# Performance work log

Hardware: AMD Instinct MI355X
Metric: run time of the kernel (lower is better)

The kernel has to match this reference:

```python
import math
import jax, jax.numpy as jnp
from jax import lax
import numpy as np

D_MODEL = 1024
BATCH = 2
SEQ = 8192
DEPTH = 1
DEC_BATCH = 128
DEC_SEQ = 4
PAST_LEN = 2048
PAGE_SIZE = 128

H_M = 4
DH_M = 128
W_M = H_M * DH_M
CHUNK = 64
F_BIAS_LO = 3.0
F_BIAS_HI = 6.0
H_D = 4
DQK_D = 64
DV_D = 2 * DQK_D
W_D = H_D * DV_D
Q_BLOCK = 128
D_FF = 2816
CONV_W = 3
EPS = 1e-6
IN_SIZES = (W_M, W_M, W_M, W_M, 2 * H_M, H_D * 2 * DQK_D, H_D * 2 * DQK_D, W_D, D_MODEL, D_MODEL)
D_IN = 4 * W_M + 2 * H_M + 2 * H_D * 2 * DQK_D + W_D + 2 * D_MODEL


def rms_norm(x, g):
    xf = x.astype(jnp.float32)
    y = xf * lax.rsqrt(jnp.mean(xf * xf, axis=-1, keepdims=True) + EPS)
    return (y * g.astype(jnp.float32)).astype(x.dtype)


def adaln_terms(c, w_ada, b_ada):
    ada = jnp.einsum('bd,de->be', c, w_ada) + b_ada
    return jnp.split(ada[:, None, :], 6, axis=-1)


def split_columns(z):
    offsets = np.cumsum(np.array(IN_SIZES))[:-1].tolist()
    return jnp.split(z, offsets, axis=-1)


def chunk_len(t):
    return CHUNK if t % CHUNK == 0 else t


def mlstm_scan(q, k, v, i_raw, logf, C0, n0, m0):
    B, T, H, Dh = q.shape
    L = chunk_len(T)
    nc = T // L

    def to_chunks(a):
        return jnp.moveaxis(a.reshape((B, nc, L) + a.shape[2:]), 1, 0)

    causal = jnp.tril(jnp.ones((L, L), dtype=bool))[None, :, :, None]

    def step(carry, blk):
        C, n, m = carry
        qb, kb, vb, ib, fb = blk
        F = jnp.cumsum(fb, axis=1)
        a = ib - F
        m_t = F + jnp.maximum(m[:, None, :], lax.cummax(a, axis=1))
        logD = jnp.where(causal, F[:, :, None, :] + a[:, None, :, :] - m_t[:, :, None, :], -jnp.inf)
        s = jnp.einsum('bthd,bshd->btsh', qb, kb) * jnp.exp(logD)
        inter = jnp.exp(F + m[:, None, :] - m_t)
        num = jnp.einsum('btsh,bshv->bthv', s, vb) + inter[..., None] * jnp.einsum('bhvd,bthd->bthv', C, qb)
        den = jnp.sum(s, axis=2) + inter * jnp.einsum('bhd,bthd->bth', n, qb)
        h = num / jnp.maximum(jnp.abs(den), jnp.exp(-m_t))[..., None]
        m_end = m_t[:, -1]
        F_end = F[:, -1]
        w_end = jnp.exp(F_end[:, None, :] + a - m_end[:, None, :])
        decay = jnp.exp(F_end + m - m_end)
        C_new = decay[..., None, None] * C + jnp.einsum('bsh,bshv,bshd->bhvd', w_end, vb, kb)
        n_new = decay[..., None] * n + jnp.einsum('bsh,bshd->bhd', w_end, kb)
        return (C_new, n_new, m_end), h

    blocks = (to_chunks(q), to_chunks(k), to_chunks(v), to_chunks(i_raw), to_chunks(logf))
    (C, n, m), hs = lax.scan(step, (C0, n0, m0), blocks)
    return jnp.moveaxis(hs, 0, 1).reshape(B, T, H, Dh), C, n, m


def mlstm_branch(mq, mk, mv, mo, mif, b_if, g_norm, C0, n0, m0):
    B, T, _ = mq.shape
    f32 = jnp.float32
    q = mq.astype(f32).reshape(B, T, H_M, DH_M)
    k = mk.astype(f32).reshape(B, T, H_M, DH_M) * (DH_M ** -0.5)
    v = mv.astype(f32).reshape(B, T, H_M, DH_M)
    gates = mif.astype(f32) + b_if.astype(f32)
    i_raw = gates[..., :H_M]
    logf = jax.nn.log_sigmoid(gates[..., H_M:])
    h, C, n, m = mlstm_scan(q, k, v, i_raw, logf, C0.astype(f32), n0.astype(f32), m0.astype(f32))
    h = rms_norm(h, g_norm.reshape(H_M, DH_M)).astype(mq.dtype)
    out = jax.nn.sigmoid(mo) * h.reshape(B, T, W_M)
    return out, C, n, m


def diff_attend(q1, q2, k1, k2, v, mask, lam):
    scale = DQK_D ** -0.5
    s1 = jnp.einsum('bqhd,bkhd->bhqk', q1, k1).astype(jnp.float32) * scale
    s2 = jnp.einsum('bqhd,bkhd->bhqk', q2, k2).astype(jnp.float32) * scale
    s1 = jnp.where(mask, s1, -jnp.inf)
    s2 = jnp.where(mask, s2, -jnp.inf)
    a = jax.nn.softmax(s1, axis=-1) - lam * jax.nn.softmax(s2, axis=-1)
    return jnp.einsum('bhqk,bkhv->bqhv', a.astype(v.dtype), v)


def diff_branch(dq, dk, dv, lq1, lk1, lq2, lk2, g_norm, lam_init, past_k, past_v):
    B, T, _ = dq.shape
    f32 = jnp.float32
    q = dq.reshape(B, T, H_D, 2 * DQK_D)
    k_rows = dk.reshape(B, T, H_D, 2 * DQK_D)
    v_rows = dv.reshape(B, T, H_D, DV_D)
    lam = (jnp.exp(jnp.sum(lq1.astype(f32) * lk1.astype(f32)))
           - jnp.exp(jnp.sum(lq2.astype(f32) * lk2.astype(f32))) + lam_init)
    q1, q2 = q[..., :DQK_D], q[..., DQK_D:]
    if past_k is None:
        k1, k2 = k_rows[..., :DQK_D], k_rows[..., DQK_D:]
        nb = T // Q_BLOCK
        key_pos = jnp.arange(T)

        def block(args):
            bi, qb1, qb2 = args
            q_pos = bi * Q_BLOCK + jnp.arange(Q_BLOCK)
            return diff_attend(qb1, qb2, k1, k2, v_rows, key_pos[None, :] <= q_pos[:, None], lam)

        def to_blocks(a):
            return jnp.moveaxis(a.reshape(B, nb, Q_BLOCK, H_D, DQK_D), 1, 0)

        o = lax.map(block, (jnp.arange(nb), to_blocks(q1), to_blocks(q2)))
        o = jnp.moveaxis(o, 0, 1).reshape(B, T, H_D, DV_D)
    else:
        past_len = past_k.shape[1]
        k_all = jnp.concatenate([past_k.astype(k_rows.dtype), k_rows], axis=1)
        v_all = jnp.concatenate([past_v.astype(v_rows.dtype), v_rows], axis=1)
        mask = jnp.arange(past_len + T)[None, :] <= past_len + jnp.arange(T)[:, None]
        o = diff_attend(q1, q2, k_all[..., :DQK_D], k_all[..., DQK_D:], v_all, mask, lam)
    o = rms_norm(o, g_norm.reshape(H_D, DV_D)) * (1.0 - lam_init)
    return o.reshape(B, T, W_D), k_rows, v_rows


def conv_ffn(h, w_up, conv_w, conv_b, w_down, conv_state):
    T = h.shape[1]
    u = jnp.einsum('btd,df->btf', h, w_up)
    a, b = u[..., :D_FF], u[..., D_FF:]
    a_ext = jnp.concatenate([conv_state.astype(a.dtype), a], axis=1)
    conv = conv_b
    for j in range(CONV_W):
        conv = conv + conv_w[j] * a_ext[:, j:j + T]
    out = jnp.einsum('btf,fd->btd', jax.nn.gelu(conv, approximate=True) * b, w_down)
    return out, a_ext[:, -(CONV_W - 1):]


def layer_forward(x, c, p, lam_init, past_k, past_v, C0, n0, m0, conv0):
    shift1, scale1, gate1, shift2, scale2, gate2 = adaln_terms(c, p['w_ada'], p['b_ada'])
    h = rms_norm(x, p['g_pre_mix']) * (1.0 + scale1) + shift1
    z = jnp.einsum('btd,de->bte', h, p['w_in'])
    mq, mk, mv, mo, mif, dq, dk, dv, gm, gd = split_columns(z)
    hm, C, n, m = mlstm_branch(mq, mk, mv, mo, mif, p['b_if'], p['g_mlstm'], C0, n0, m0)
    hd, k_rows, v_rows = diff_branch(dq, dk, dv, p['lq1'], p['lk1'], p['lq2'], p['lk2'],
                                     p['g_diff'], lam_init, past_k, past_v)
    merged = (jax.nn.sigmoid(gm) * jnp.einsum('btw,wd->btd', hm, p['w_proj_m'])
              + jax.nn.sigmoid(gd) * jnp.einsum('btw,wd->btd', hd, p['w_proj_d']))
    y = jnp.einsum('btd,de->bte', merged, p['w_out'])
    x = x + gate1 * rms_norm(y, p['g_post_mix'])
    h2 = rms_norm(x, p['g_pre_ffn']) * (1.0 + scale2) + shift2
    f, conv_new = conv_ffn(h2, p['w_up'], p['conv_w'], p['conv_b'], p['w_down'], conv0)
    x = x + gate2 * rms_norm(f, p['g_post_ffn'])
    return x, k_rows, v_rows, C, n, m, conv_new


def setup_inputs(seed: int = 0) -> dict:
    key = jax.random.key(seed)
    ks = jax.random.split(key, 40)
    n_pages = PAST_LEN // PAGE_SIZE
    n_used = DEC_BATCH * n_pages
    n_pool = (n_used * 5) // 4

    def nrm(k, shape, scale=1.0):
        return scale * jax.random.normal(k, shape, jnp.float32)

    def gain(k, shape):
        return 1.0 + 0.05 * jax.random.normal(k, shape, jnp.float32)

    page_table = jax.random.permutation(ks[6], n_pool)[:n_used].reshape(DEC_BATCH, n_pages).astype(jnp.int32)
    f_bias = jnp.broadcast_to(jnp.linspace(F_BIAS_LO, F_BIAS_HI, H_M, dtype=jnp.float32), (DEPTH, H_M))
    b_if = jnp.concatenate([nrm(ks[16], (DEPTH, H_M), 0.1), f_bias + nrm(ks[17], (DEPTH, H_M), 0.1)], axis=-1)
    return {
        'x_prompt': nrm(ks[0], (BATCH, SEQ, D_MODEL)),
        'x_sample': nrm(ks[1], (DEC_BATCH, DEC_SEQ, D_MODEL)),
        'c_prompt': nrm(ks[2], (BATCH, D_MODEL)),
        'c_sample': nrm(ks[3], (DEC_BATCH, D_MODEL)),
        'cache_k': nrm(ks[4], (DEPTH, n_pool, PAGE_SIZE, H_D, 2 * DQK_D)),
        'cache_v': nrm(ks[5], (DEPTH, n_pool, PAGE_SIZE, H_D, DV_D)),
        'page_table': page_table,
        'state_C': nrm(ks[7], (DEPTH, DEC_BATCH, H_M, DH_M, DH_M), 0.1),
        'state_n': nrm(ks[8], (DEPTH, DEC_BATCH, H_M, DH_M), 0.1),
        'state_m': jax.random.uniform(ks[9], (DEPTH, DEC_BATCH, H_M), jnp.float32, 0.0, 4.0),
        'state_conv': nrm(ks[10], (DEPTH, DEC_BATCH, CONV_W - 1, D_FF)),
        'w_ada': nrm(ks[11], (DEPTH, D_MODEL, 6 * D_MODEL), 0.5 * D_MODEL ** -0.5),
        'b_ada': nrm(ks[12], (DEPTH, 6 * D_MODEL), 0.01),
        'g_pre_mix': gain(ks[13], (DEPTH, D_MODEL)),
        'g_post_mix': gain(ks[14], (DEPTH, D_MODEL)),
        'w_in': nrm(ks[15], (DEPTH, D_MODEL, D_IN), D_MODEL ** -0.5),
        'b_if': b_if,
        'g_mlstm': gain(ks[18], (DEPTH, W_M)),
        'lambda_q1': nrm(ks[19], (DEPTH, DQK_D), 0.1),
        'lambda_k1': nrm(ks[20], (DEPTH, DQK_D), 0.1),
        'lambda_q2': nrm(ks[21], (DEPTH, DQK_D), 0.1),
        'lambda_k2': nrm(ks[22], (DEPTH, DQK_D), 0.1),
        'g_diff': gain(ks[23], (DEPTH, W_D)),
        'w_proj_m': nrm(ks[24], (DEPTH, W_M, D_MODEL), W_M ** -0.5),
        'w_proj_d': nrm(ks[25], (DEPTH, W_D, D_MODEL), W_D ** -0.5),
        'w_out': nrm(ks[26], (DEPTH, D_MODEL, D_MODEL), D_MODEL ** -0.5),
        'g_pre_ffn': gain(ks[27], (DEPTH, D_MODEL)),
        'g_post_ffn': gain(ks[28], (DEPTH, D_MODEL)),
        'w_up': nrm(ks[29], (DEPTH, D_MODEL, 2 * D_FF), D_MODEL ** -0.5),
        'conv_w': nrm(ks[30], (DEPTH, CONV_W, D_FF), CONV_W ** -0.5),
        'conv_b': nrm(ks[31], (DEPTH, D_FF), 0.01),
        'w_down': nrm(ks[32], (DEPTH, D_FF, D_MODEL), D_FF ** -0.5),
    }


def reference(x_prompt, x_sample, c_prompt, c_sample, cache_k, cache_v, page_table,
              state_C, state_n, state_m, state_conv, w_ada, b_ada, g_pre_mix, g_post_mix,
              w_in, b_if, g_mlstm, lambda_q1, lambda_k1, lambda_q2, lambda_k2, g_diff,
              w_proj_m, w_proj_d, w_out, g_pre_ffn, g_post_ffn, w_up, conv_w, conv_b, w_down):
    f32 = jnp.float32
    B = x_prompt.shape[0]
    n_seq, n_pages = page_table.shape
    page = cache_k.shape[2]
    xp, xs = x_prompt, x_sample
# ... rest of the reference not shown
```

## Files before the change

kernel.hip:

```cpp
#include <hip/hip_runtime.h>
#include <cstdio>
#include <cstdint>

#define LAS __attribute__((address_space(3)))
#define GAS __attribute__((address_space(1)))
typedef unsigned short bf16_t;
typedef short bf16x8 __attribute__((ext_vector_type(8)));
typedef short s16x4 __attribute__((ext_vector_type(4)));
typedef short v4i16_t __attribute__((ext_vector_type(4)));
typedef float f32x2 __attribute__((ext_vector_type(2)));
typedef float f32x4 __attribute__((ext_vector_type(4)));
typedef float f32x16 __attribute__((ext_vector_type(16)));
typedef unsigned u32x2 __attribute__((ext_vector_type(2)));
typedef unsigned u32x4 __attribute__((ext_vector_type(4)));
typedef __bf16 bf16x2_t __attribute__((ext_vector_type(2)));
typedef GAS unsigned gu32;

constexpr int DM = 1024, TP = 8192, MP = 16384, MS = 512, MT = MP + MS;
constexpr int NSEQ = 128, TS = 4, NPAGES = 16, PAGE = 128, PAST = 2048;
constexpr int DIN = 5640, ZP = 5632, DFF = 2816;
constexpr int ZQ = 0, ZK = 512, ZV = 1024, ZO = 1536, ZDQ = 2048, ZDK = 2560, ZDV = 3072, ZGM = 3584, ZGD = 4608;
constexpr float EPS = 1e-6f, LAM_INIT = 0.2f, LOG2E = 1.4426950408889634f;
constexpr float QSCALE = 0.125f * LOG2E;
constexpr float KSCALE = 0.08838834764831845f;
// ... 495 lines not shown
}
__device__ __forceinline__ void smlstm_unit(const Frame& F, int u) {
    const int n = u >> 2, h = u & 3, tid = F.tid, lane = F.lane, wid = F.wave;
    const int mrow = MP + 4 * n;
    LAS float* qs = (LAS float*)F.lds; LAS float* ks = qs + 512; LAS float* vs = ks + 512; LAS float* numI = vs + 512; LAS float* Sm = numI + 512; LAS float* nq = Sm + 16; LAS float* red = nq + 4;
    { const int t = tid >> 7, d = tid & 127; const bf16_t* z = FP_Z + (size_t)(mrow + t) * ZP + h * 128 + d;
      qs[tid] = bf2f(z[ZQ]); ks[tid] = bf2f(z[ZK]); vs[tid] = bf2f(z[ZV]); }
    LAS float* gl = red + 8;
    const float m0 = FP_state_m[n * 4 + h];
    if (tid < 4) { float cum = 0.f, am = -INFINITY, at = 0.f;
      for (int t = 0; t <= tid; ++t) { cum += FP_LF[(size_t)(mrow + t) * 4 + h]; at = FP_IG[(size_t)(mrow + t) * 4 + h] - cum; am = fmaxf(am, at); }
      const float mxv = fmaxf(m0, am);
      gl[tid] = cum; gl[4 + tid] = at; gl[8 + tid] = mxv; gl[12 + tid] = __expf(m0 - mxv); gl[16 + tid] = cum + mxv; }
    WG_BAR();
    const float m_end = gl[19], Fend = gl[3], decay = __expf(Fend + m0 - m_end);
    const float wend0 = __expf(Fend + gl[4] - m_end), wend1 = __expf(Fend + gl[5] - m_end), wend2 = __expf(Fend + gl[6] - m_end), wend3 = __expf(Fend + gl[7] - m_end);
#pragma unroll
    for (int k = 0; k < 2; ++k) { const int pid = 2 * wid + k, t = pid >> 2, s = pid & 3;
        float d = qs[t * 128 + lane] * ks[s * 128 + lane] + qs[t * 128 + 64 + lane] * ks[s * 128 + 64 + lane]; d = wave_sum(d);
        if (lane == 0) Sm[pid] = (s <= t) ? d * __expf(gl[4 + s] - gl[8 + t]) : 0.f; }
    if (wid < 4) { const float* n0 = FP_state_n + (size_t)u * 128; float d = n0[lane] * qs[wid * 128 + lane] + n0[64 + lane] * qs[wid * 128 + 64 + lane]; d = wave_sum(d); if (lane == 0) nq[wid] = d; }
    { const int vrow = tid >> 2, dq = tid & 3;
      const float* c0 = FP_state_C + ((size_t)u * 128 + vrow) * 128 + 32 * dq; float* co = FP_out + OFF_CS + ((size_t)u * 128 + vrow) * 128 + 32 * dq;
      f32x4 cv[8];
#pragma unroll
      for (int i = 0; i < 8; ++i) cv[i] = *(const f32x4*)(c0 + 4 * i);
      float ps[4]; float coef[4];
      ps[0] = 0.f; ps[1] = 0.f; ps[2] = 0.f; ps[3] = 0.f;
      coef[0] = wend0 * vs[vrow]; coef[1] = wend1 * vs[128 + vrow]; coef[2] = wend2 * vs[256 + vrow]; coef[3] = wend3 * vs[384 + vrow];
#pragma unroll
      for (int i = 0; i < 8; ++i) { f32x4 cn = cv[i] * decay;
#pragma unroll
          for (int t = 0; t < 4; ++t) { const f32x4 qv = *(const LAS f32x4*)(qs + t * 128 + 32 * dq + 4 * i), kv = *(const LAS f32x4*)(ks + t * 128 + 32 * dq + 4 * i);
              ps[t] += (cv[i].x * qv.x + cv[i].y * qv.y) + (cv[i].z * qv.z + cv[i].w * qv.w); cn += kv * coef[t]; }
          *(f32x4*)(co + 4 * i) = cn; }
#pragma unroll
      for (int t = 0; t < 4; ++t) { ps[t] += __shfl_xor(ps[t], 1); ps[t] += __shfl_xor(ps[t], 2); if (dq == 0) numI[t * 128 + vrow] = ps[t]; } }
    WG_BAR();
    { const int t = tid >> 7, v = tid & 127;
      const float it = gl[12 + t], mtt = gl[16 + t];
      float num = it * numI[tid], den = it * nq[t];
#pragma unroll
      for (int s = 0; s < 4; ++s) { const float sv = Sm[t * 4 + s]; num += sv * vs[s * 128 + v]; den += sv; }
      const float hval = num / fmaxf(fabsf(den), __expf(-mtt));
      const float ssw = wave_sum(hval * hval); if (lane == 0) red[wid] = ssw;
      WG_BAR();
      const float rms = rsqrtf((red[2 * t] + red[2 * t + 1]) * (1.f / 128.f) + EPS);
      const float mo = bf2f(FP_Z[(size_t)(mrow + t) * ZP + ZO + h * 128 + v]);
      FP_HM[(size_t)(mrow + t) * 512 + h * 128 + v] = f2bf(hval * rms * FP_g_mlstm[h * 128 + v] * sigmoidf_(mo));
      if (tid < 128) { const float n0v = FP_state_n[(size_t)u * 128 + tid]; float nn = decay * n0v;
          nn += wend0 * ks[tid] + wend1 * ks[128 + tid] + wend2 * ks[256 + tid] + wend3 * ks[384 + tid];
          FP_out[OFF_NS + (size_t)u * 128 + tid] = nn; }
      if (tid == 0) FP_out[OFF_MS + u] = m_end; }
    WG_BAR();
}
__device__ __forceinline__ void mlstm_scan_item(const Frame& F, int item) {
    const int bh = item >> 5, j = item & 31, e = 512 * j + F.tid; const bool nthr = (j == 0 && F.tid < 128);
    float C = 0.f, m = 0.f, nacc = 0.f;
    const float* Ub = FP_U + (size_t)bh * 128 * 16384 + e; bf16_t* Cp = FP_CPREV + (size_t)bh * 128 * 16384 + e;
    for (int c0 = 0; c0 < 128; c0 += 32) {
        float uu[32], un[32];
#pragma unroll
        for (int i = 0; i < 32; ++i) { uu[i] = Ub[(size_t)(c0 + i) * 16384]; un[i] = nthr ? FP_NU[(size_t)(bh * 128 + c0 + i) * 128 + F.tid] : 0.f; }
#pragma unroll
        for (int i = 0; i < 32; ++i) { const int c = c0 + i; const float fs = FP_ST[2 * (bh * 128 + c)], ml = FP_ST[2 * (bh * 128 + c) + 1];
            Cp[(size_t)c * 16384] = f2bf(C);
            if (nthr) FP_NPREV[(size_t)(bh * 128 + c) * 128 + F.tid] = nacc;
            if (j == 0 && F.tid == 0) FP_MPREV[bh * 128 + c] = m;
            const float mn = fs + fmaxf(m, ml), dec = __expf(fs + m - mn), sc = __expf(fs + ml - mn);
            C = dec * C + sc * uu[i]; nacc = dec * nacc + sc * un[i]; m = mn; }
    }
    FP_out[OFF_CP + (size_t)bh * 16384 + e] = C;
    if (nthr) FP_out[OFF_NP + bh * 128 + F.tid] = nacc;
    if (j == 0 && F.tid == 0) FP_out[OFF_MP + bh] = m;
}
__device__ __forceinline__ void glds16(const void* gsrc, unsigned lds_dst);
__device__ __forceinline__ void mlstm_C_group(const Frame& F, int grp) {
    int tid_ = F.tid; asm volatile("" : "+v"(tid_));
    const int lane = tid_ & 63, wid = F.wave, r32 = lane & 31, hi = lane >> 5, ci = wid >> 1, tt = wid & 1;
    const int u = 4 * grp + ci, bh = u >> 7, c = u & 127, b = bh >> 2, h = bh & 3, m0 = b * TP + c * 64;
    LAS unsigned char* Vt = F.lds + ci * 16384;
    LAS float* Fa = (LAS float*)(F.lds + 65536 + wid * 1024); LAS float* aa = Fa + 64; LAS float* Aa = aa + 64;
    {
        const unsigned lds0 = (unsigned)(uintptr_t)Vt;
#pragma unroll
        for (int k = 0; k < 8; ++k) { const int bb = 8 * tt + k, c4 = bb >> 2, kg = bb & 3;
            glds16(FP_Z + (size_t)(m0 + kg * 16 + (lane >> 2)) * ZP + ZV + h * 128 + c4 * 32 + (lane & 3) * 8, (unsigned)__builtin_amdgcn_readfirstlane(lds0 + bb * 1024)); }
    }
    {
        const float lf = FP_LF[(size_t)(m0 + lane) * 4 + h], ig = FP_IG[(size_t)(m0 + lane) * 4 + h];
        const float Fc = wave_scan_sum(lf, lane), a = ig - Fc, Ac = wave_scan_max(a, lane);
        Fa[lane] = Fc; aa[lane] = a; Aa[lane] = Ac;
    }
    const int t = 32 * tt + r32;
    const float mprev = FP_MPREV[u];
    bf16x8 qf[8];
    { const bf16_t* qp = FP_Z + (size_t)(m0 + t) * ZP + ZQ + h * 128 + 8 * hi;
#pragma unroll
      for (int st = 0; st < 8; ++st) qf[st] = *(const bf16x8*)(qp + 16 * st); }
    const float Ft = Fa[t], At = Aa[t], mxt = fmaxf(mprev, At), mt = Ft + mxt, inter = __expf(mprev - mxt);
    float dq = 0.f;
    { const float* np = FP_NPREV + (size_t)u * 128 + 8 * hi;
#pragma unroll
      for (int st = 0; st < 8; ++st) { const f32x4 n0 = *(const f32x4*)(np + 16 * st), n1 = *(const f32x4*)(np + 16 * st + 4); f32x4 q0, q1; unpack8(__builtin_bit_cast(u32x4, qf[st]), q0, q1);
          dq += (q0.x * n0.x + q0.y * n0.y) + (q0.z * n0.z + q0.w * n0.w) + (q1.x * n1.x + q1.y * n1.y) + (q1.z * n1.z + q1.w * n1.w); } }
    dq += __shfl_xor(dq, 32);
    f32x16 acc[4];
#pragma unroll
    for (int vt = 0; vt < 4; ++vt) { for (int i = 0; i < 16; ++i) acc[vt][i] = 0.f;
        const bf16_t* cp = FP_CPREV + (size_t)u * 16384 + (size_t)(32 * vt + r32) * 128 + 8 * hi;
#pragma unroll
        for (int st = 0; st < 8; ++st) acc[vt] = MFMA32(*(const bf16x8*)(cp + 16 * st), qf[st], acc[vt]);
#pragma unroll
        for (int i = 0; i < 16; ++i) acc[vt][i] *= inter; }
    asm volatile("s_waitcnt vmcnt(0) lgkmcnt(0)\n\ts_barrier" ::: "memory");
    float den = 0.f;
    const int vh = (lane >> 4) & 1, q4 = (lane & 15) >> 2, p = lane & 3;
    const int vlane = (4 * hi + q4) * 64 + (16 * vh + 4 * p) * 2;
    for (int sub = 0; sub <= tt; ++sub) {
        f32x16 sacc; for (int i = 0; i < 16; ++i) sacc[i] = 0.f;
        { const bf16_t* kp = FP_Z + (size_t)(m0 + 32 * sub + r32) * ZP + ZK + h * 128 + 8 * hi;
#pragma unroll
          for (int st = 0; st < 8; ++st) sacc = MFMA32(*(const bf16x8*)(kp + 16 * st), qf[st], sacc); }
#pragma unroll
        for (int g = 0; g < 4; ++g) { const f32x4 av = *(const LAS f32x4*)(aa + 32 * sub + 8 * g + 4 * hi);
#pragma unroll
            for (int k = 0; k < 4; ++k) { const int sidx = 32 * sub + 8 * g + 4 * hi + k; const float wgt = (sidx <= t) ? __expf(av[k] - mxt) : 0.f; const float val = (sidx <= t) ? sacc[4 * g + k] * wgt : 0.f; sacc[4 * g + k] = val; den += val; } }
#pragma unroll
        for (int s2 = 0; s2 < 2; ++s2) {
            const bf16x8 pb = pack8((f32x4){sacc[8 * s2], sacc[8 * s2 + 1], sacc[8 * s2 + 2], sacc[8 * s2 + 3]}, (f32x4){sacc[8 * s2 + 4], sacc[8 * s2 + 5], sacc[8 * s2 + 6], sacc[8 * s2 + 7]});
            const LAS unsigned char* va = Vt + vlane + (2 * sub + s2) * 1024;
#pragma unroll
            for (int vt = 0; vt < 4; ++vt) acc[vt] = MFMA32(cat4(tr_rd(va + vt * 4096), tr_rd(va + vt * 4096 + 512)), pb, acc[vt]);
        }
    }
    den += __shfl_xor(den, 32);
    den += inter * dq;
    const float rden = 1.f / fmaxf(fabsf(den), __expf(-mt));
    float ss = 0.f;
#pragma unroll
    for (int vt = 0; vt < 4; ++vt) for (int i = 0; i < 16; ++i) { acc[vt][i] *= rden; ss += acc[vt][i] * acc[vt][i]; }
    ss += __shfl_xor(ss, 32);
    const float rms = rsqrtf(ss * (1.f / 128.f) + EPS);
#pragma unroll
    for (int vt = 0; vt < 4; ++vt)
#pragma unroll
        for (int g = 0; g < 4; ++g) { const int v = 32 * vt + 8 * g + 4 * hi;
            const f32x4 gv = *(const f32x4*)(FP_g_mlstm + h * 128 + v); const u32x2 mo = *(const u32x2*)(FP_Z + (size_t)(m0 + t) * ZP + ZO + h * 128 + v);
            u32x2 o; o.x = pk2(acc[vt][4 * g] * rms * gv.x * sigmoidf_(bflo(mo.x)), acc[vt][4 * g + 1] * rms * gv.y * sigmoidf_(bfhi(mo.x)));
            o.y = pk2(acc[vt][4 * g + 2] * rms * gv.z * sigmoidf_(bflo(mo.y)), acc[vt][4 * g + 3] * rms * gv.w * sigmoidf_(bfhi(mo.y)));
            *(u32x2*)(FP_HM + (size_t)(m0 + t) * 512 + h * 128 + v) = o; }
    asm volatile("s_waitcnt lgkmcnt(0)\n\ts_barrier" ::: "memory");
}
constexpr int AT_SLOT = 24576, AT_VOFF = 8192, AT_NSLOT = 3;
constexpr float AT_THR = 8.f;
__device__ __forceinline__ void glds16(const void* gsrc, unsigned lds_dst) { unsigned keep;
    asm volatile("s_mov_b32 %0, m0\n\ts_mov_b32 m0, %2\n\ts_nop 0\n\tglobal_load_lds_dwordx4 %1, off\n\ts_mov_b32 m0, %0" : "=&s"(keep) : "v"(gsrc), "s"(lds_dst) : "memory"); }
#define AT_WAIT_BAR(N) asm volatile("s_waitcnt vmcnt(" #N ") lgkmcnt(0)\n\ts_barrier" ::: "memory")
__device__ __forceinline__ void attn_half_unit(const Frame& F, int bh, int qb, int map, float* Odst) {
    int tid_ = F.tid; asm volatile("" : "+v"(tid_));
    const int b = bh >> 2, h = bh & 3, lane = tid_ & 63, wid = F.wave, r32 = lane & 31, hi = lane >> 5;
    const int rowbase = b * TP, q0 = qb * 256, qrow = q0 + 32 * wid + r32;
    const bf16_t* Zb = FP_Z + (size_t)rowbase * ZP;
    const unsigned lds0 = (unsigned)(uintptr_t)F.lds;
    const bf16_t* ksrc = Zb + (size_t)lane * ZP + ZDK + h * 128 + map * 64 + wid * 8;
    const bf16_t* vsrc0 = Zb + (size_t)(((2 * wid) & 3) * 16 + (lane >> 2)) * ZP + ZDV + h * 128 + ((2 * wid) >> 2) * 32 + (lane & 3) * 8;
    const bf16_t* vsrc1 = vsrc0 + (size_t)16 * ZP;
    const unsigned kdst = lds0 + wid * 1024, vdst = lds0 + AT_VOFF + 2 * wid * 1024;
#define AT_DMA(t, slot) do { const size_t adv_ = (size_t)(t) * 64 * ZP; const unsigned so_ = (unsigned)(slot) * AT_SLOT; \
        glds16(ksrc + adv_, (unsigned)__builtin_amdgcn_readfirstlane(kdst + so_)); glds16(vsrc0 + adv_, (unsigned)__builtin_amdgcn_readfirstlane(vdst + so_)); \
        glds16(vsrc1 + adv_, (unsigned)__builtin_amdgcn_readfirstlane(vdst + so_ + 1024u)); } while (0)
    bf16x8 qf[4];
    { const bf16_t* qp = Zb + (size_t)qrow * ZP + ZDQ + h * 128 + map * 64 + 8 * hi;
#pragma unroll
      for (int st = 0; st < 4; ++st) qf[st] = *(const bf16x8*)(qp + 16 * st); }
    const int NT = 4 * qb + 4;
    AT_DMA(0, 0); AT_DMA(1, 1);
    f32x16 o[4];
#pragma unroll
    for (int vt = 0; vt < 4; ++vt) for (int i = 0; i < 16; ++i) o[vt][i] = 0.f;
    f32x16 negm; for (int i = 0; i < 16; ++i) negm[i] = 0.f;
    float mhat = 0.f, lrun = 0.f;
    const int vh = (lane >> 4) & 1, q4 = (lane & 15) >> 2, p = lane & 3;
    const int vlane = AT_VOFF + (4 * hi + q4) * 64 + (16 * vh + 4 * p) * 2;
    const int klane = hi * 1024 + r32 * 16;
    const int wlast = q0 + 32 * wid + 31, wfirst = q0 + 32 * wid;
    int slot = 0, slot2 = 2;
    for (int j = 0; j < NT; ++j) {
        if (j + 1 < NT) AT_WAIT_BAR(3); else AT_WAIT_BAR(0);
        if (j + 2 < NT) AT_DMA(j + 2, slot2);
        if (64 * j <= wlast) {
            const LAS unsigned char* kb = F.lds + slot * AT_SLOT + klane;
            f32x16 p0 = negm, p1 = negm;
#pragma unroll
            for (int st = 0; st < 4; ++st) { const bf16x8 k0 = *(const LAS bf16x8*)(kb + st * 2048), k1 = *(const LAS bf16x8*)(kb + st * 2048 + 512);
                p0 = MFMA32(k0, qf[st], p0); p1 = MFMA32(k1, qf[st], p1); }
            if (64 * j + 63 > wfirst) {
#pragma unroll
                for (int i = 0; i < 16; ++i) { const int key = 64 * j + crow(i, hi); if (key > qrow) p0[i] = -INFINITY; if (key + 32 > qrow) p1[i] = -INFINITY; }
            }
            float mx = fmaxf(p0[0], p1[0]);
#pragma unroll
            for (int i = 1; i < 16; ++i) mx = fmaxf(mx, fmaxf(p0[i], p1[i]));
            mx = fmaxf(mx, __shfl_xor(mx, 32));
            if (j == 0 || __any(mx > AT_THR)) {
                const float dl = (j == 0) ? mx : fmaxf(mx, 0.f), f = __builtin_amdgcn_exp2f(-dl);
                mhat += dl; lrun *= f;
#pragma unroll
                for (int i = 0; i < 16; ++i) { p0[i] -= dl; p1[i] -= dl; negm[i] = -mhat; }
#pragma unroll
                for (int vt = 0; vt < 4; ++vt) for (int i = 0; i < 16; ++i) o[vt][i] *= f;
            }
            float rsum = 0.f;
#pragma unroll
            for (int i = 0; i < 16; ++i) { p0[i] = __builtin_amdgcn_exp2f(p0[i]); p1[i] = __builtin_amdgcn_exp2f(p1[i]); rsum += p0[i] + p1[i]; }
            lrun += rsum;
            const LAS unsigned char* vb = F.lds + slot * AT_SLOT + vlane;
#pragma unroll
            for (int sub = 0; sub < 2; ++sub) {
#pragma unroll
                for (int s2 = 0; s2 < 2; ++s2) {
                    bf16x8 pb;
                    if (sub == 0) pb = pack8((f32x4){p0[8 * s2], p0[8 * s2 + 1], p0[8 * s2 + 2], p0[8 * s2 + 3]}, (f32x4){p0[8 * s2 + 4], p0[8 * s2 + 5], p0[8 * s2 + 6], p0[8 * s2 + 7]});
                    else          pb = pack8((f32x4){p1[8 * s2], p1[8 * s2 + 1], p1[8 * s2 + 2], p1[8 * s2 + 3]}, (f32x4){p1[8 * s2 + 4], p1[8 * s2 + 5], p1[8 * s2 + 6], p1[8 * s2 + 7]});
                    const LAS unsigned char* va = vb + (2 * sub + s2) * 1024;
#pragma unroll
                    for (int vt = 0; vt < 4; ++vt) o[vt] = MFMA32(cat4(tr_rd(va + vt * 4096), tr_rd(va + vt * 4096 + 512)), pb, o[vt]);
                }
            }
        }
        slot = (slot == AT_NSLOT - 1) ? 0 : slot + 1; slot2 = (slot2 == AT_NSLOT - 1) ? 0 : slot2 + 1;
    }
    lrun += __shfl_xor(lrun, 32);
    const float rl = 1.f / lrun;
    float* op = Odst + (size_t)(rowbase + qrow) * 512 + h * 128 + 4 * hi;
#pragma unroll
    for (int vt = 0; vt < 4; ++vt)
#pragma unroll
        for (int g = 0; g < 4; ++g) *(f32x4*)(op + 32 * vt + 8 * g) = (f32x4){o[vt][4 * g] * rl, o[vt][4 * g + 1] * rl, o[vt][4 * g + 2] * rl, o[vt][4 * g + 3] * rl};
    AT_WAIT_BAR(0);
#undef AT_DMA
}
__device__ __forceinline__ float lambda_full(const Frame& F, int lane) {
    const float a = wave_sum(FP_lq1[lane] * FP_lk1[lane]), b = wave_sum(FP_lq2[lane] * FP_lk2[lane]);
    return __expf(a) - __expf(b) + LAM_INIT;
}
__device__ __forceinline__ void attn_combine_rows(const Frame& F) {
    const int lane = F.lane, gw = F.vcu * NWAVES + F.wave, NGW = F.G * NWAVES;
    const float lam = lambda_full(F, lane);
    const f32x4 g0 = *(const f32x4*)(FP_g_diff + 8 * lane), g1 = *(const f32x4*)(FP_g_diff + 8 * lane + 4);
    for (int m = gw; m < MP; m += NGW) {
        const float* a = FP_O1 + (size_t)m * 512 + 8 * lane; const float* bb = FP_O2 + (size_t)m * 512 + 8 * lane;
        const f32x4 x0 = *(const f32x4*)a - *(const f32x4*)bb * lam, x1 = *(const f32x4*)(a + 4) - *(const f32x4*)(bb + 4) * lam;
        float ss = (x0.x * x0.x + x0.y * x0.y) + (x0.z * x0.z + x0.w * x0.w) + (x1.x * x1.x + x1.y * x1.y) + (x1.z * x1.z + x1.w * x1.w);
        ss += __shfl_xor(ss, 1); ss += __shfl_xor(ss, 2); ss += __shfl_xor(ss, 4); ss += __shfl_xor(ss, 8);
        const float rms = rsqrtf(ss * (1.f / 128.f) + EPS) * (1.f - LAM_INIT);
        *(bf16x8*)(FP_HD + (size_t)m * 512 + 8 * lane) = pack8(x0 * rms * g0, x1 * rms * g1);
    }
}
constexpr int SB_P = 2064;
__device__ __forceinline__ void decode_unit(const Frame& F, int u, float lam) {
    int tid_ = F.tid; asm volatile("" : "+v"(tid_));
    const int n = u >> 2, h = u & 3, tid = tid_, lane = tid_ & 63, wid = F.wave;
    const int mrow = MP + 4 * n;
    LAS float* Sbuf = (LAS float*)F.lds;
    LAS float* part = Sbuf + 8 * SB_P;
    LAS float* rlv = part + 8192;
    LAS float* red = rlv + 8;
    const int* pt = FP_page_table + n * NPAGES;
    const int c16 = lane & 15, g = lane >> 4;
    bf16x8 bq[4];
#pragma unroll
    for (int st = 0; st < 4; ++st) { const bool ok = (c16 < 4 && st < 2) || (c16 >= 4 && c16 < 8 && st >= 2);
        const bf16x8 v = *(const bf16x8*)(FP_Z + (size_t)(mrow + (c16 & 3)) * ZP + ZDQ + h * 128 + 32 * st + 8 * g);
        const bf16x8 zz = {0, 0, 0, 0, 0, 0, 0, 0}; bq[st] = ok ? v : zz; }
    const int hh = lane >> 5, l5 = lane & 31;
    const char* vpool = (const char*)FP_cache_v; const char* kpool = (const char*)FP_cache_k;
    const unsigned voff = (((unsigned)pt[2 * wid + hh] * PAGE) * 4u + (unsigned)h) * 512u + 16u * (unsigned)l5;
#define NTL(p) __builtin_nontemporal_load((const f32x4*)(p))
#define VLD(row) NTL(vpool + (voff + 2048u * (unsigned)(row)))
    f32x4 va[8], vb[8];
    {
        const unsigned ko0 = (((unsigned)pt[2 * wid] * PAGE + (unsigned)c16) * 4u + (unsigned)h) * 512u + 32u * (unsigned)g;
        const unsigned ko1 = (((unsigned)pt[2 * wid + 1] * PAGE + (unsigned)c16) * 4u + (unsigned)h) * 512u + 32u * (unsigned)g;
        f32x4 ka[16], kb[8];
#define KLOAD(dst, ti) do { const unsigned ko_ = (((ti) < 8) ? ko0 : ko1) + 32768u * (unsigned)((ti) & 7); \
            _Pragma("unroll") for (int st = 0; st < 4; ++st) { dst[2 * st] = NTL(kpool + (ko_ + 128u * st)); dst[2 * st + 1] = NTL(kpool + (ko_ + 128u * st + 16u)); } } while (0)
#define KTILE(src, ti) do { f32x4 acc_ = {0.f, 0.f, 0.f, 0.f}; \
            _Pragma("unroll") for (int st = 0; st < 4; ++st) acc_ = MFMA16(pack8(src[2 * st], src[2 * st + 1]), bq[st], acc_); \
            if (c16 < 8) *(LAS f32x4*)(Sbuf + c16 * SB_P + 256 * wid + 16 * (ti) + 4 * g) = acc_; } while (0)
        KLOAD(ka, 0); KLOAD((ka + 8), 1); KLOAD(kb, 2);
        for (int ip = 0; ip < 12; ip += 3) {
            KTILE(ka, ip); KTILE((ka + 8), ip + 1); KLOAD(ka, ip + 3); KLOAD((ka + 8), ip + 4);
            KTILE(kb, ip + 2); KLOAD(kb, ip + 5);
        }
        KTILE(ka, 12); KTILE((ka + 8), 13); KLOAD(ka, 15);
#pragma unroll
        for (int kk = 0; kk < 8; ++kk) va[kk] = VLD(kk);
        KTILE(kb, 14);
#pragma unroll
        for (int kk = 0; kk < 8; ++kk) vb[kk] = VLD(8 + kk);
        KTILE(ka, 15);
#undef KLOAD
#undef KTILE
        if (wid == 0) {
            f32x4 acc = {0.f, 0.f, 0.f, 0.f};
#pragma unroll
            for (int st = 0; st < 4; ++st) { const bf16x8 v = *(const bf16x8*)(FP_Z + (size_t)(mrow + (c16 & 3)) * ZP + ZDK + h * 128 + 32 * st + 8 * g);
                const bf16x8 zz = {0, 0, 0, 0, 0, 0, 0, 0}; const bf16x8 av = (c16 < 4) ? v : zz; acc = MFMA16(av, bq[st], acc); }
            if (g == 0 && c16 < 8) { const int t = c16 & 3; f32x4 m;
                m.x = acc.x; m.y = (1 <= t) ? acc.y : -INFINITY; m.z = (2 <= t) ? acc.z : -INFINITY; m.w = (3 <= t) ? acc.w : -INFINITY;
                *(LAS f32x4*)(Sbuf + c16 * SB_P + PAST) = m; }
        }
    }
    WG_BAR();
    {
        LAS float* col = Sbuf + wid * SB_P; float mx = -INFINITY;
        for (int k = lane; k < PAST + 4; k += 64) mx = fmaxf(mx, col[k]);
        mx = wave_max(mx); float sm = 0.f;
        for (int k = lane; k < PAST + 4; k += 64) { const float pv = __builtin_amdgcn_exp2f(col[k] - mx); col[k] = pv; sm += pv; }
        sm = wave_sum(sm); if (lane == 0) rlv[wid] = 1.f / sm;
    }
    WG_BAR();
    {
        const LAS float* pbase = Sbuf + 256 * wid + 128 * hh;
        f32x4 acc[8];
#pragma unroll
        for (int c = 0; c < 8; ++c) acc[c] = (f32x4){0.f, 0.f, 0.f, 0.f};
#define VSTEP(buf, t8) do { f32x4 vc_[8]; _Pragma("unroll") for (int kk = 0; kk < 8; ++kk) vc_[kk] = buf[kk]; \
            if ((t8) + 2 < 16) { _Pragma("unroll") for (int kk = 0; kk < 8; ++kk) buf[kk] = VLD(8 * ((t8) + 2) + kk); } \
            _Pragma("unroll") for (int c = 0; c < 8; ++c) { const f32x4 p0_ = *(const LAS f32x4*)(pbase + c * SB_P + 8 * (t8)), p1_ = *(const LAS f32x4*)(pbase + c * SB_P + 8 * (t8) + 4); \
                acc[c] += vc_[0] * p0_.x + vc_[1] * p0_.y + vc_[2] * p0_.z + vc_[3] * p0_.w + vc_[4] * p1_.x + vc_[5] * p1_.y + vc_[6] * p1_.z + vc_[7] * p1_.w; } } while (0)
        for (int t8 = 0; t8 < 16; t8 += 2) { VSTEP(va, t8); VSTEP(vb, t8 + 1); }
#undef VSTEP
        if (wid == 0) {
#pragma unroll
            for (int s = 0; s < 4; ++s) { const u32x2 vv = *(const u32x2*)(FP_Z + (size_t)(mrow + s) * ZP + ZDV + h * 128 + 4 * l5);
                const f32x4 vf = {bflo(vv.x), bfhi(vv.x), bflo(vv.y), bfhi(vv.y)};
#pragma unroll
                for (int c = 0; c < 8; ++c) { const float pp = (hh == 0) ? Sbuf[c * SB_P + PAST + s] : 0.f; acc[c] += vf * pp; } }
        }
#pragma unroll
        for (int c = 0; c < 8; ++c) { acc[c].x += __shfl_xor(acc[c].x, 32); acc[c].y += __shfl_xor(acc[c].y, 32); acc[c].z += __shfl_xor(acc[c].z, 32); acc[c].w += __shfl_xor(acc[c].w, 32);
            if (hh == 0) *(LAS f32x4*)(part + (wid * 8 + c) * 128 + 4 * l5) = acc[c]; }
    }
    WG_BAR();
    { const int t = tid >> 7, v = tid & 127; float o1 = 0.f, o2 = 0.f;
#pragma unroll
      for (int w = 0; w < 8; ++w) { o1 += part[(w * 8 + t) * 128 + v]; o2 += part[(w * 8 + 4 + t) * 128 + v]; }
      const float ov = o1 * rlv[t] - lam * o2 * rlv[4 + t];
      const float ssw = wave_sum(ov * ov); if (lane == 0) red[wid] = ssw;
      WG_BAR();
      const float rms = rsqrtf((red[2 * t] + red[2 * t + 1]) * (1.f / 128.f) + EPS) * (1.f - LAM_INIT);
      FP_HD[(size_t)(mrow + t) * 512 + h * 128 + v] = f2bf(ov * rms * FP_g_diff[h * 128 + v]); }
    WG_BAR();
}
__device__ __forceinline__ void rows_post_mix(const Frame& F) {
    const int lane = F.lane, gw = F.vcu * NWAVES + F.wave, NGW = F.G * NWAVES;
    const int r_lo = (int)(((long)gw * MT) / NGW), r_hi = (int)(((long)(gw + 1) * MT) / NGW);
    f32x4 gpm[4], gpf[4], g1[4], sh2[4], sc2[4], yn[4], xn[4];
#pragma unroll
    for (int j = 0; j < 4; ++j) { gpm[j] = *(const f32x4*)(FP_g_post_mix + 4 * lane + 256 * j); gpf[j] = *(const f32x4*)(FP_g_pre_ffn + 4 * lane + 256 * j); g1[j] = gpm[j]; sh2[j] = gpm[j]; sc2[j] = gpm[j]; yn[j] = gpm[j]; xn[j] = gpm[j]; }
    int ccur = -1;
    if (r_lo < r_hi) { const float* xr = xrow_of(F, r_lo); const bf16_t* yr = FP_Y + (size_t)r_lo * DM;
#pragma unroll
        for (int j = 0; j < 4; ++j) { { const u32x2 yy = *(const u32x2*)(yr + 4 * lane + 256 * j); yn[j] = (f32x4){bflo(yy.x), bfhi(yy.x), bflo(yy.y), bfhi(yy.y)}; } xn[j] = *(const f32x4*)(xr + 4 * lane + 256 * j); } }
    for (int m = r_lo; m < r_hi; ++m) {
        f32x4 y[4], x1[4]; float ss = 0.f;
#pragma unroll
        for (int j = 0; j < 4; ++j) { y[j] = yn[j]; x1[j] = xn[j]; }
        if (m + 1 < r_hi) { const float* xr = xrow_of(F, m + 1); const bf16_t* yr = FP_Y + (size_t)(m + 1) * DM;
#pragma unroll
            for (int j = 0; j < 4; ++j) { { const u32x2 yy = *(const u32x2*)(yr + 4 * lane + 256 * j); yn[j] = (f32x4){bflo(yy.x), bfhi(yy.x), bflo(yy.y), bfhi(yy.y)}; } xn[j] = *(const f32x4*)(xr + 4 * lane + 256 * j); } }
        const int cr = crow_of(m);
        if (cr != ccur) { ccur = cr; const float* ada = FP_ADA + (size_t)cr * 6144;
#pragma unroll
            for (int j = 0; j < 4; ++j) { const int c = 4 * lane + 256 * j; g1[j] = *(const f32x4*)(ada + 2048 + c) * gpm[j]; sh2[j] = *(const f32x4*)(ada + 3072 + c); sc2[j] = (*(const f32x4*)(ada + 4096 + c) + 1.f) * gpf[j]; } }
#pragma unroll
        for (int j = 0; j < 4; ++j) ss += (y[j].x * y[j].x + y[j].y * y[j].y) + (y[j].z * y[j].z + y[j].w * y[j].w);
        const float rs = rsqrtf(wave_sum(ss) * (1.f / DM) + EPS); float s1 = 0.f;
#pragma unroll
        for (int j = 0; j < 4; ++j) { const int c = 4 * lane + 256 * j;
            x1[j] = x1[j] + g1[j] * (y[j] * rs); *(f32x4*)(FP_out + OFF_Y + (size_t)m * DM + c) = x1[j];
            s1 += (x1[j].x * x1[j].x + x1[j].y * x1[j].y) + (x1[j].z * x1[j].z + x1[j].w * x1[j].w); }
        const float r1 = rsqrtf(wave_sum(s1) * (1.f / DM) + EPS);
// ... 180 lines not shown
```

Before: 1.471 ms.

## Deepen attention DMA ring to four slots and software-pipeline K/V LDS reads

```diff
diff --git a/kernel.hip b/kernel.hip
--- a/kernel.hip
+++ b/kernel.hip
@@ -671,7 +671,7 @@
             *(u32x2*)(FP_HM + (size_t)(m0 + t) * 512 + h * 128 + v) = o; }
     asm volatile("s_waitcnt lgkmcnt(0)\n\ts_barrier" ::: "memory");
 }
-constexpr int AT_SLOT = 24576, AT_VOFF = 8192, AT_NSLOT = 3;
+constexpr int AT_SLOT = 24576, AT_VOFF = 8192, AT_NSLOT = 4;
 constexpr float AT_THR = 8.f;
 __device__ __forceinline__ void glds16(const void* gsrc, unsigned lds_dst) { unsigned keep;
     asm volatile("s_mov_b32 %0, m0\n\ts_mov_b32 m0, %2\n\ts_nop 0\n\tglobal_load_lds_dwordx4 %1, off\n\ts_mov_b32 m0, %0" : "=&s"(keep) : "v"(gsrc), "s"(lds_dst) : "memory"); }
@@ -694,7 +694,7 @@
 #pragma unroll
       for (int st = 0; st < 4; ++st) qf[st] = *(const bf16x8*)(qp + 16 * st); }
     const int NT = 4 * qb + 4;
-    AT_DMA(0, 0); AT_DMA(1, 1);
+    AT_DMA(0, 0); AT_DMA(1, 1); AT_DMA(2, 2);
     f32x16 o[4];
 #pragma unroll
     for (int vt = 0; vt < 4; ++vt) for (int i = 0; i < 16; ++i) o[vt][i] = 0.f;
@@ -704,16 +704,29 @@
     const int vlane = AT_VOFF + (4 * hi + q4) * 64 + (16 * vh + 4 * p) * 2;
     const int klane = hi * 1024 + r32 * 16;
     const int wlast = q0 + 32 * wid + 31, wfirst = q0 + 32 * wid;
-    int slot = 0, slot2 = 2;
+#define AT_SCHED() __builtin_amdgcn_sched_barrier(0)
+#define AT_KRD(i0, kbase) do { kf[i0] = *(const LAS bf16x8*)((kbase) + ((i0) >> 1) * 2048 + ((i0) & 1) * 512); kf[(i0) + 1] = *(const LAS bf16x8*)((kbase) + (((i0) + 1) >> 1) * 2048 + (((i0) + 1) & 1) * 512); } while (0)
+#define AT_VRD(dst, g, vbase) do { _Pragma("unroll") for (int vt = 0; vt < 4; ++vt) dst[vt] = cat4(tr_rd((vbase) + (g) * 1024 + vt * 4096), tr_rd((vbase) + (g) * 1024 + vt * 4096 + 512)); } while (0)
+#define AT_PB(g) (((g) >> 1) == 0 ? pack8((f32x4){p0[8 * ((g) & 1)], p0[8 * ((g) & 1) + 1], p0[8 * ((g) & 1) + 2], p0[8 * ((g) & 1) + 3]}, (f32x4){p0[8 * ((g) & 1) + 4], p0[8 * ((g) & 1) + 5], p0[8 * ((g) & 1) + 6], p0[8 * ((g) & 1) + 7]}) \
+                                  : pack8((f32x4){p1[8 * ((g) & 1)], p1[8 * ((g) & 1) + 1], p1[8 * ((g) & 1) + 2], p1[8 * ((g) & 1) + 3]}, (f32x4){p1[8 * ((g) & 1) + 4], p1[8 * ((g) & 1) + 5], p1[8 * ((g) & 1) + 6], p1[8 * ((g) & 1) + 7]}))
+#define AT_PV(src, g) do { const bf16x8 pb_ = AT_PB(g); _Pragma("unroll") for (int vt = 0; vt < 4; ++vt) o[vt] = MFMA32(src[vt], pb_, o[vt]); } while (0)
+    AT_WAIT_BAR(3);
+    bf16x8 kf[8];
+    { const LAS unsigned char* kb = F.lds + klane; AT_KRD(0, kb); AT_KRD(2, kb); AT_KRD(4, kb); AT_KRD(6, kb); }
+    int slot = 0, slot1 = 1, slot3 = 3;
     for (int j = 0; j < NT; ++j) {
-        if (j + 1 < NT) AT_WAIT_BAR(3); else AT_WAIT_BAR(0);
-        if (j + 2 < NT) AT_DMA(j + 2, slot2);
+        if (j + 3 < NT) AT_DMA(j + 3, slot3);
         if (64 * j <= wlast) {
-            const LAS unsigned char* kb = F.lds + slot * AT_SLOT + klane;
+            const LAS unsigned char* vb = F.lds + slot * AT_SLOT + vlane;
+            const LAS unsigned char* kn = F.lds + slot1 * AT_SLOT + klane;
+            const bool knext = (j + 1 < NT);
             f32x16 p0 = negm, p1 = negm;
 #pragma unroll
-            for (int st = 0; st < 4; ++st) { const bf16x8 k0 = *(const LAS bf16x8*)(kb + st * 2048), k1 = *(const LAS bf16x8*)(kb + st * 2048 + 512);
-                p0 = MFMA32(k0, qf[st], p0); p1 = MFMA32(k1, qf[st], p1); }
+            for (int st = 0; st < 4; ++st) { p0 = MFMA32(kf[2 * st], qf[st], p0); p1 = MFMA32(kf[2 * st + 1], qf[st], p1); }
+            AT_SCHED();
+            bf16x8 vfA[4], vfB[4];
+            AT_VRD(vfA, 0, vb);
+            AT_SCHED();
             if (64 * j + 63 > wfirst) {
 #pragma unroll
                 for (int i = 0; i < 16; ++i) { const int key = 64 * j + crow(i, hi); if (key > qrow) p0[i] = -INFINITY; if (key + 32 > qrow) p1[i] = -INFINITY; }
@@ -734,22 +747,20 @@
 #pragma unroll
             for (int i = 0; i < 16; ++i) { p0[i] = __builtin_amdgcn_exp2f(p0[i]); p1[i] = __builtin_amdgcn_exp2f(p1[i]); rsum += p0[i] + p1[i]; }
             lrun += rsum;
-            const LAS unsigned char* vb = F.lds + slot * AT_SLOT + vlane;
-#pragma unroll
-            for (int sub = 0; sub < 2; ++sub) {
-#pragma unroll
-                for (int s2 = 0; s2 < 2; ++s2) {
-                    bf16x8 pb;
-                    if (sub == 0) pb = pack8((f32x4){p0[8 * s2], p0[8 * s2 + 1], p0[8 * s2 + 2], p0[8 * s2 + 3]}, (f32x4){p0[8 * s2 + 4], p0[8 * s2 + 5], p0[8 * s2 + 6], p0[8 * s2 + 7]});
-                    else          pb = pack8((f32x4){p1[8 * s2], p1[8 * s2 + 1], p1[8 * s2 + 2], p1[8 * s2 + 3]}, (f32x4){p1[8 * s2 + 4], p1[8 * s2 + 5], p1[8 * s2 + 6], p1[8 * s2 + 7]});
-                    const LAS unsigned char* va = vb + (2 * sub + s2) * 1024;
-#pragma unroll
-                    for (int vt = 0; vt < 4; ++vt) o[vt] = MFMA32(cat4(tr_rd(va + vt * 4096), tr_rd(va + vt * 4096 + 512)), pb, o[vt]);
-                }
-            }
-        }
-        slot = (slot == AT_NSLOT - 1) ? 0 : slot + 1; slot2 = (slot2 == AT_NSLOT - 1) ? 0 : slot2 + 1;
-    }
+            AT_SCHED();
+            AT_VRD(vfB, 1, vb); if (knext) AT_KRD(0, kn); AT_SCHED(); AT_PV(vfA, 0); AT_SCHED();
+            AT_VRD(vfA, 2, vb); if (knext) AT_KRD(2, kn); AT_SCHED(); AT_PV(vfB, 1); AT_SCHED();
+            AT_VRD(vfB, 3, vb); if (knext) AT_KRD(4, kn); AT_SCHED(); AT_PV(vfA, 2); AT_SCHED();
+            if (knext) AT_KRD(6, kn); AT_SCHED(); AT_PV(vfB, 3); AT_SCHED();
+        }
+        if (j + 3 < NT) AT_WAIT_BAR(3); else AT_WAIT_BAR(0);
+        slot = slot1; slot1 = (slot1 == AT_NSLOT - 1) ? 0 : slot1 + 1; slot3 = (slot3 == AT_NSLOT - 1) ? 0 : slot3 + 1;
+    }
+#undef AT_SCHED
+#undef AT_KRD
+#undef AT_VRD
+#undef AT_PB
+#undef AT_PV
     lrun += __shfl_xor(lrun, 32);
     const float rl = 1.f / lrun;
     float* op = Odst + (size_t)(rowbase + qrow) * 512 + h * 128 + 4 * hi;
```

Result: faster. 1.416 ms (-3.7%).
